# Optimization experiments

Measured on AMD Instinct MI355X. Metric: run time of the kernel, lower is better.

The kernel has to match this reference:

```python
"""Two-layer hybrid streaming-encoder trunk (Hymba-style parallel head groups).

Each layer: RMSNorm -> ONE combined input projection whose columns are split among
three token mixers that read the same normalised input:
  A) chunked softmax attention (U2 / streaming Conformer) over a 9-chunk key band
     (own chunk + 8 previous chunks) with a learned clipped relative-position bias,
  B) Mamba-2 SSD mixer (grouped B/C, causal depthwise conv on x/B/C, chunked scan,
     SiLU output gate with grouped gated RMSNorm),
  C) Conformer convolution module (GLU -> causal depthwise conv width 31 ->
     LayerNorm over channels -> swish),
 then concatenation over head groups -> ONE output projection -> residual add;
 then RMSNorm -> SwiGLU FFN -> residual add.  Final RMSNorm.

Input  x: (BATCH, SEQ, D_MODEL) float32.  Output: (BATCH, SEQ, D_MODEL).
"""
import math
import jax, jax.numpy as jnp
from jax import lax

D_MODEL = 1024
BATCH = 2
SEQ = 8192
DEPTH = 2

CHUNK = 64

A_HEADS = 4
A_HEAD_DIM = 64
A_DIM = A_HEADS * A_HEAD_DIM
LEFT_CHUNKS = 8
BAND = (LEFT_CHUNKS + 1) * CHUNK
MAX_REL = 128
N_REL = 2 * MAX_REL + 1

B_HEADS = 8
B_HEAD_DIM = 64
B_DIM = B_HEADS * B_HEAD_DIM
B_GROUPS = 2
B_STATE = 128
B_CONV = 4
XBC_DIM = B_DIM + 2 * B_GROUPS * B_STATE

C_DIM = 256
C_KERNEL = 31

D_MIX = A_DIM + B_DIM + C_DIM

OFF_Q = 0
OFF_K = OFF_Q + A_DIM
OFF_V = OFF_K + A_DIM
OFF_Z = OFF_V + A_DIM
OFF_XBC = OFF_Z + B_DIM
OFF_DT = OFF_XBC + XBC_DIM
OFF_GLU = OFF_DT + B_HEADS
N_IN = OFF_GLU + 2 * C_DIM

D_FF = int(math.ceil(8 * D_MODEL / 3 / 256) * 256)

EPS = 1e-6
NEG_INF = -1e30


def rms_norm(x, g):
    xf = x.astype(jnp.float32)
    y = xf * lax.rsqrt(jnp.mean(xf * xf, axis=-1, keepdims=True) + EPS)
    return (y * g.astype(jnp.float32)).astype(x.dtype)


def layer_norm(x, g, b):
    xf = x.astype(jnp.float32)
    mu = jnp.mean(xf, axis=-1, keepdims=True)
    var = jnp.mean(jnp.square(xf - mu), axis=-1, keepdims=True)
    y = (xf - mu) * lax.rsqrt(var + EPS)
    return (y * g.astype(jnp.float32) + b.astype(jnp.float32)).astype(x.dtype)


def causal_dwconv(x, w, b):
    """Causal depthwise conv over positions. x (B,S,C), w (K,C), b (C,)."""
    k, c = w.shape
    xp = jnp.pad(x, ((0, 0), (k - 1, 0), (0, 0)))
    y = lax.conv_general_dilated(
        xp, w.astype(x.dtype)[:, None, :], window_strides=(1,), padding="VALID",
        dimension_numbers=("NWC", "WIO", "NWC"), feature_group_count=c)
    return y + b.astype(x.dtype)


def chunked_rel_attention(q, k, v, rel_bias):
    """q,k,v (B,S,H,Dh); rel_bias (H, N_REL). Each chunk attends to itself + LEFT_CHUNKS previous chunks."""
    bsz, s, h, dh = q.shape
    nc = s // CHUNK
    qc = q.reshape(bsz, nc, CHUNK, h, dh)
    pad = ((0, 0), (LEFT_CHUNKS * CHUNK, 0), (0, 0), (0, 0))
    kp = jnp.pad(k, pad).reshape(bsz, nc + LEFT_CHUNKS, CHUNK, h, dh)
    vp = jnp.pad(v, pad).reshape(bsz, nc + LEFT_CHUNKS, CHUNK, h, dh)
    band_idx = jnp.arange(nc)[:, None] + jnp.arange(LEFT_CHUNKS + 1)[None, :]
    kb = kp[:, band_idx].reshape(bsz, nc, BAND, h, dh)
    vb = vp[:, band_idx].reshape(bsz, nc, BAND, h, dh)
    scores = jnp.einsum("bcqhd,bckhd->bhcqk", qc, kb).astype(jnp.float32) * (dh ** -0.5)
    qi = jnp.arange(CHUNK)
    kj = jnp.arange(BAND)
    rel = qi[:, None] + LEFT_CHUNKS * CHUNK - kj[None, :]
    rel = jnp.clip(rel, -MAX_REL, MAX_REL) + MAX_REL
    bias = rel_bias.astype(jnp.float32)[:, rel]
    valid = (jnp.arange(nc)[:, None] + kj[None, :] // CHUNK) >= LEFT_CHUNKS
    scores = scores + bias[None, :, None]
    scores = jnp.where(valid[None, None, :, None, :], scores, NEG_INF)
    p = jax.nn.softmax(scores, axis=-1).astype(v.dtype)
    o = jnp.einsum("bhcqk,bckhd->bcqhd", p, vb)
    return o.reshape(bsz, s, h * dh)


def ssd_scan(x, a, bm, cm):
    """Mamba-2 SSD chunked scan.
    x (B,S,H,P) dt-scaled input; a (B,S,H) log-decay dt*A; bm, cm (B,S,G,N).
    Returns y (B,S,H,P) float32."""
    bsz, s, h, p = x.shape
    nc = s // CHUNK
    rep = h // bm.shape[2]
    bh = jnp.repeat(bm, rep, axis=2).astype(jnp.float32)
    ch = jnp.repeat(cm, rep, axis=2).astype(jnp.float32)
    n = bh.shape[-1]
    xc = x.astype(jnp.float32).reshape(bsz, nc, CHUNK, h, p)
    bc = bh.reshape(bsz, nc, CHUNK, h, n)
    cc = ch.reshape(bsz, nc, CHUNK, h, n)
    ac = a.astype(jnp.float32).reshape(bsz, nc, CHUNK, h)
    a_cs = jnp.cumsum(ac, axis=2)
    causal = jnp.tril(jnp.ones((CHUNK, CHUNK), dtype=bool))[None, None, :, :, None]
    seg = a_cs[:, :, :, None, :] - a_cs[:, :, None, :, :]
    decay = jnp.exp(jnp.where(causal, seg, -jnp.inf))
    scores = jnp.einsum("bclhn,bcshn->bclsh", cc, bc) * decay
    y_diag = jnp.einsum("bclsh,bcshp->bclhp", scores, xc)
    decay_to_end = jnp.exp(a_cs[:, :, -1:, :] - a_cs)
    chunk_states = jnp.einsum("bclhn,bclh,bclhp->bchpn", bc, decay_to_end, xc)
    chunk_decay = jnp.exp(a_cs[:, :, -1, :])

    def step(state, inp):
        s_c, d_c = inp
        return state * d_c[..., None, None] + s_c, state

    init = jnp.zeros((bsz, h, p, n), dtype=chunk_states.dtype)
    _, prev = lax.scan(step, init, (jnp.moveaxis(chunk_states, 1, 0), jnp.moveaxis(chunk_decay, 1, 0)))
    prev = jnp.moveaxis(prev, 0, 1)
    y_off = jnp.einsum("bclhn,bchpn,bclh->bclhp", cc, prev, jnp.exp(a_cs))
    return (y_diag + y_off).reshape(bsz, s, h, p)


def ssd_mixer(z, xbc, dt_raw, conv_w, conv_b, dt_bias, a_log, d_skip, norm_g):
    bsz, s, _ = z.shape
    xbc = jax.nn.silu(causal_dwconv(xbc, conv_w, conv_b))
    xs = xbc[..., :B_DIM].reshape(bsz, s, B_HEADS, B_HEAD_DIM)
    bm = xbc[..., B_DIM:B_DIM + B_GROUPS * B_STATE].reshape(bsz, s, B_GROUPS, B_STATE)
    cm = xbc[..., B_DIM + B_GROUPS * B_STATE:].reshape(bsz, s, B_GROUPS, B_STATE)
    dt = jax.nn.softplus(dt_raw.astype(jnp.float32) + dt_bias.astype(jnp.float32))
    a = -jnp.exp(a_log.astype(jnp.float32))
    y = ssd_scan(xs.astype(jnp.float32) * dt[..., None], dt * a, bm, cm)
    y = y + xs.astype(jnp.float32) * d_skip.astype(jnp.float32)[:, None]
    y = y.reshape(bsz, s, B_DIM) * jax.nn.silu(z.astype(jnp.float32))
    yg = y.reshape(bsz, s, B_GROUPS, B_DIM // B_GROUPS)
    yg = yg * lax.rsqrt(jnp.mean(yg * yg, axis=-1, keepdims=True) + EPS)
    y = yg.reshape(bsz, s, B_DIM) * norm_g.astype(jnp.float32)
    return y.astype(z.dtype)


def conformer_conv(u, dw_w, dw_b, ln_g, ln_b):
    """u (B,S,2*C_DIM) pointwise-projected input; returns (B,S,C_DIM).
    Final pointwise projection is the C_DIM-row block of the shared output projection."""
    a, g = jnp.split(u, 2, axis=-1)
    h = a * jax.nn.sigmoid(g)
    h = causal_dwconv(h, dw_w, dw_b)
    h = layer_norm(h, ln_g, ln_b)
    return jax.nn.silu(h)


def setup_inputs(seed: int = 0) -> dict:
    key = jax.random.key(seed)
    ks = jax.random.split(key, 24)
    f32 = jnp.float32
    L = DEPTH
    nrm = lambda k, shape, scale: jax.random.normal(k, shape, f32) * scale
    dt0 = jnp.exp(jax.random.uniform(ks[8], (L, B_HEADS), f32, math.log(1e-3), math.log(1e-1)))
    return {
        "x": nrm(ks[0], (BATCH, SEQ, D_MODEL), 1.0),
        "norm1_g": 1.0 + nrm(ks[1], (L, D_MODEL), 0.02),
        "w_in": nrm(ks[2], (L, D_MODEL, N_IN), D_MODEL ** -0.5),
        "attn_rel_bias": nrm(ks[3], (L, A_HEADS, N_REL), 0.5),
        "ssm_conv_w": nrm(ks[4], (L, B_CONV, XBC_DIM), B_CONV ** -0.5),
        "ssm_conv_b": nrm(ks[5], (L, XBC_DIM), 0.02),
        "ssm_dt_bias": dt0 + jnp.log(-jnp.expm1(-dt0)),
        "ssm_a_log": jnp.log(jax.random.uniform(ks[6], (L, B_HEADS), f32, 1.0, 16.0)),
        "ssm_d": 1.0 + nrm(ks[7], (L, B_HEADS), 0.1),
        "ssm_norm_g": 1.0 + nrm(ks[9], (L, B_DIM), 0.02),
        "conv_dw_w": nrm(ks[10], (L, C_KERNEL, C_DIM), C_KERNEL ** -0.5),
        "conv_dw_b": nrm(ks[11], (L, C_DIM), 0.02),
        "conv_ln_g": 1.0 + nrm(ks[12], (L, C_DIM), 0.02),
        "conv_ln_b": nrm(ks[13], (L, C_DIM), 0.02),
        "w_out": nrm(ks[14], (L, D_MIX, D_MODEL), D_MIX ** -0.5),
        "norm2_g": 1.0 + nrm(ks[15], (L, D_MODEL), 0.02),
        "ffn_w_gate": nrm(ks[16], (L, D_MODEL, D_FF), D_MODEL ** -0.5),
        "ffn_w_up": nrm(ks[17], (L, D_MODEL, D_FF), D_MODEL ** -0.5),
        "ffn_w_down": nrm(ks[18], (L, D_FF, D_MODEL), D_FF ** -0.5),
        "final_norm_g": 1.0 + nrm(ks[19], (D_MODEL,), 0.02),
    }


def reference(x, norm1_g, w_in, attn_rel_bias, ssm_conv_w, ssm_conv_b, ssm_dt_bias,
              ssm_a_log, ssm_d, ssm_norm_g, conv_dw_w, conv_dw_b, conv_ln_g, conv_ln_b,
              w_out, norm2_g, ffn_w_gate, ffn_w_up, ffn_w_down, final_norm_g):
    bsz, s, _ = x.shape
    for l in range(DEPTH):
        h = rms_norm(x, norm1_g[l])
        proj = h @ w_in[l]
        q = proj[..., OFF_Q:OFF_K].reshape(bsz, s, A_HEADS, A_HEAD_DIM)
        k = proj[..., OFF_K:OFF_V].reshape(bsz, s, A_HEADS, A_HEAD_DIM)
        v = proj[..., OFF_V:OFF_Z].reshape(bsz, s, A_HEADS, A_HEAD_DIM)
        out_a = chunked_rel_attention(q, k, v, attn_rel_bias[l])
        out_b = ssd_mixer(proj[..., OFF_Z:OFF_XBC], proj[..., OFF_XBC:OFF_DT],
                          proj[..., OFF_DT:OFF_GLU], ssm_conv_w[l], ssm_conv_b[l],
                          ssm_dt_bias[l], ssm_a_log[l], ssm_d[l], ssm_norm_g[l])
        out_c = conformer_conv(proj[..., OFF_GLU:N_IN], conv_dw_w[l], conv_dw_b[l],
                               conv_ln_g[l], conv_ln_b[l])
        mix = jnp.concatenate([out_a, out_b, out_c], axis=-1)
        x = x + mix @ w_out[l]
        h = rms_norm(x, norm2_g[l])
        x = x + (jax.nn.silu(h @ ffn_w_gate[l]) * (h @ ffn_w_up[l])) @ ffn_w_down[l]
    return rms_norm(x, final_norm_g)
```

## Files before the change

kernel.hip:

```cpp
#include <hip/hip_runtime.h>
#include <hip/hip_cooperative_groups.h>
#include <cstdio>
#include <cstdint>
namespace cg = cooperative_groups;
namespace pg8 {
#define PG8_LAS __attribute__((address_space(3)))
typedef unsigned short bf16_t;
typedef short bf16x8 __attribute__((ext_vector_type(8)));
typedef float f32x4 __attribute__((ext_vector_type(4)));
typedef unsigned u32x4 __attribute__((ext_vector_type(4)));
constexpr int BM = 256, BK = 64, HALF = 128, HTB = HALF * BK * 2  , STAGE_BYTES = 8 * HTB, NXCD = 8, WGM = 8;

__host__ __device__ __forceinline__ int lds_byte(int r, int c) { const int st = (r >> 4) * 2 + (c >> 5), rr = r & 15, cc = c & 31, ob = rr * 64 + cc * 2; return st * 1024 + (ob ^ (((ob >> 9) & 1) << 5)); }
__host__ __device__ __forceinline__ void stage_rc(int b, int& R, int& C) { const int st = b / 1024, sb = b % 1024, swz = sb ^ (((sb >> 9) & 1) << 5); R = (st >> 1) * 16 + swz / 64; C = (st & 1) * 32 + (swz % 64) / 2; }
__host__ __device__ __forceinline__ int perm32(int rho) { const int n = rho >> 4, i = rho & 15; return 8 * (i >> 2) + 4 * n + (i & 3); }

struct Unit { int pm, pn, idx; };
struct Gemm { const bf16_t* A; const bf16_t* Bt; int M, N, K; };

struct StaticOrder {
    int nM, nN, nwg, G, c;
    __host__ __device__ void init(int M, int N, int G_, int c_) { nM = M / BM; nN = N / BM; nwg = nM * nN; G = G_; c = c_; }
    __host__ __device__ bool next(int i, Unit& u) const {
        const long L = (long)i * G + c; if (L >= nwg) return false; u.idx = i;
// ... 263 lines not shown

template <class T> __device__ __forceinline__ T* launder(T* p) { asm volatile("" : "+s"(p)); return p; }
struct Args { const float* in[20]; float* out; unsigned char* ws; int ph_lo, ph_hi, coop, pad; };
struct Ctx {
    LAS unsigned char* lds; int tid, lane, wave, bid, nblk;
    const float* in[20]; float* out;
    bf16 *Win, *Wout, *Wgu, *Wdn, *xb, *mix, *states, *proj;
    float *ssq, *dtraw, *cdecay;
};

struct P0Item { const float* W; const float* gain; bf16* WT; int nsrc, col, valid, K, drow, k0; };
__device__ __forceinline__ P0Item p0_decode(const Ctx& C, int it) {
    constexpr int I_IN = 16 * 96, I_OUT = 16 * 32, I_GU = 16 * 176, I_DN = 44 * 32, I_L = I_IN + I_OUT + I_GU + I_DN;
    P0Item P; const int l = it / I_L; int r = it % I_L;
    if (r < I_IN) {
        const int kb = r / 96, n0 = 32 * (r % 96);
        int col, valid;
        if (n0 < 2304) { col = n0; valid = 32; } else if (n0 < 2816) { col = n0 + 8; valid = 32; } else if (n0 == 2816) { col = 2304; valid = 8; } else { col = 0; valid = 0; }
        P.W = C.in[2] + (size_t)l * 1024 * 2824; P.nsrc = 2824; P.col = col; P.valid = valid; P.gain = C.in[1] + l * 1024; P.K = 1024; P.WT = C.Win + (size_t)l * 3072 * 1024; P.drow = n0; P.k0 = 64 * kb;
        return P;
    }
    r -= I_IN;
    if (r < I_OUT) { const int kb = r / 32, n0 = 32 * (r % 32);
        P.W = C.in[14] + (size_t)l * 1024 * 1024; P.nsrc = 1024; P.col = n0; P.valid = 32; P.gain = nullptr; P.K = 1024; P.WT = C.Wout + (size_t)l * 1024 * 1024; P.drow = n0; P.k0 = 64 * kb; return P; }
    r -= I_OUT;
    if (r < I_GU) { const int kb = r / 176, n0 = 32 * (r % 176); const int t = n0 >> 8, hs = (n0 >> 7) & 1, i = n0 & 127;
        P.W = (hs ? C.in[17] : C.in[16]) + (size_t)l * 1024 * 2816; P.nsrc = 2816; P.col = 128 * t + i; P.valid = 32; P.gain = C.in[15] + l * 1024; P.K = 1024; P.WT = C.Wgu + (size_t)l * 5632 * 1024; P.drow = n0; P.k0 = 64 * kb; return P; }
    r -= I_GU;
    { const int kb = r / 32, n0 = 32 * (r % 32);
        P.W = C.in[18] + (size_t)l * 2816 * 1024; P.nsrc = 1024; P.col = n0; P.valid = 32; P.gain = nullptr; P.K = 2816; P.WT = C.Wdn + (size_t)l * 1024 * 2816; P.drow = n0; P.k0 = 64 * kb; return P; }
}
__device__ __forceinline__ void p0_load(const P0Item& P, float (&wv)[32], int lane) {
    const int c31 = lane & 31;
#pragma unroll
    for (int i = 0; i < 32; ++i) { const int kk = 2 * i + (lane >> 5); wv[i] = (c31 < P.valid) ? __builtin_nontemporal_load(P.W + (size_t)(P.k0 + kk) * P.nsrc + P.col + c31) : 0.f; }
}
__device__ __forceinline__ void p0_finish(const P0Item& P, float (&wv)[32], LAS float* scr, int lane) {
    const int c31 = lane & 31;
    if (P.gain) {
#pragma unroll
        for (int i = 0; i < 32; ++i) wv[i] *= P.gain[P.k0 + 2 * i + (lane >> 5)];
    }
#pragma unroll
    for (int i = 0; i < 32; ++i) scr[(2 * i + (lane >> 5)) * 33 + c31] = wv[i];
    const int c = lane & 7;
#pragma unroll
    for (int j = 0; j < 4; ++j) {
        const int n = (lane >> 3) + 8 * j; const LAS float* s = scr + (8 * c) * 33 + n;
        u32x4 o; o.x = pk2(s[0 * 33], s[1 * 33]); o.y = pk2(s[2 * 33], s[3 * 33]); o.z = pk2(s[4 * 33], s[5 * 33]); o.w = pk2(s[6 * 33], s[7 * 33]);
        *(u32x4*)(P.WT + (size_t)(P.drow + n) * P.K + P.k0 + 8 * c) = o;
    }
}
__device__ __forceinline__ void p0_convert(const Ctx& C, int it_begin, int it_end, int gw, int NGW, LAS float* scr, int lane) {
#pragma unroll 1
    for (int it = it_begin + gw; it < it_end; it += NGW) {
        float wa[32];
        const P0Item pa = p0_decode(C, it);
        p0_load(pa, wa, lane);
        p0_finish(pa, wa, scr, lane);
    }
}
constexpr int P0_FIRST = 16 * 96;
constexpr int P0_SPLIT = (16 * 96 + 16 * 32 + 16 * 176 + 44 * 32) + 16 * 96;
constexpr int P0_ALL = 2 * (16 * 96 + 16 * 32 + 16 * 176 + 44 * 32);
#ifndef M1P
#define M1P 7
#endif
__device__ __forceinline__ void ssd_dt_acs(const Ctx& C, int layer, int ck, LAS float* sDT, LAS float* sACS, LAS float* sW, bool has_w, int lane, int wave) {
    const int h = wave, t0 = ck * 64;
    const float raw = C.dtraw[(size_t)(t0 + lane) * 8 + h] + C.in[6][layer * 8 + h];
    const float dt = fmaxf(raw, 0.f) + log1pf(expf(-fabsf(raw)));
    const float av = -expf(C.in[7][layer * 8 + h]) * dt;
    float cs = av;
#pragma unroll
    for (int o = 1; o < 64; o <<= 1) { const float v = __int_as_float(__builtin_amdgcn_ds_bpermute(((lane - o) & 63) << 2, __float_as_int(cs))); if (lane >= o) cs += v; }
    const float aend = __int_as_float(__builtin_amdgcn_readlane(__float_as_int(cs), 63));
    sDT[h * 64 + lane] = dt; sACS[h * 64 + lane] = cs;
    if (has_w) { sW[h * 64 + lane] = dt * expf(aend - cs); if (lane == 63) C.cdecay[ck * 8 + h] = expf(cs); }
}

__device__ __forceinline__ void mix1_phase(const Ctx& C, int layer) {
    LAS float* sDT = (LAS float*)(C.lds); LAS float* sACS = (LAS float*)(C.lds + 2048); LAS float* sW = (LAS float*)(C.lds + 4096);
    LAS bf16* sT = (LAS bf16*)(C.lds + 8192);
    LAS float* sBias = (LAS float*)(C.lds + 122880);
    for (int i = C.tid; i < 4 * 257; i += 512) sBias[i] = C.in[3][layer * 4 * 257 + i] * LOG2E;
    for (int ck = ((C.nblk & 7) == 0 ? (C.bid & 7) * (C.nblk >> 3) + (C.bid >> 3) : C.bid); ck < NCHUNK; ck += C.nblk) {
        int tid = C.tid; asm volatile("" : "+v"(tid));
        const int lane = tid & 63, wave = __builtin_amdgcn_readfirstlane(tid >> 6), fr = lane & 15, fq = lane >> 4;
        const int cin = ck & 127, t0 = ck * 64; const bool first = (cin == 0);
        const float* cw = launder(C.in[4]) + (size_t)layer * 4 * 1024; const float* cb = launder(C.in[5]) + layer * 1024;
        ssd_dt_acs(C, layer, ck, sDT, sACS, sW, true, lane, wave);
        __syncthreads();
        if (tid < 384) {
            const int ch0 = 2 * tid;
            const f32x2 w0 = *(const f32x2*)(cw + 0 * 1024 + ch0), w1 = *(const f32x2*)(cw + 1 * 1024 + ch0), w2 = *(const f32x2*)(cw + 2 * 1024 + ch0), w3 = *(const f32x2*)(cw + 3 * 1024 + ch0);
            const f32x2 bb = *(const f32x2*)(cb + ch0);
            const unsigned* src = (const unsigned*)(C.proj + (size_t)t0 * NPROJ + PJ_XBC + ch0);
            f32x2 xm3 = {0.f, 0.f}, xm2 = {0.f, 0.f}, xm1 = {0.f, 0.f};
            if (!first) { const unsigned a = src[-3 * (NPROJ / 2)], b = src[-2 * (NPROJ / 2)], c = src[-1 * (NPROJ / 2)];
                xm3 = (f32x2){bflo(a), bfhi(a)}; xm2 = (f32x2){bflo(b), bfhi(b)}; xm1 = (f32x2){bflo(c), bfhi(c)}; }
            const int hh = ch0 >> 6; const bool isx = ch0 < 512;
#pragma unroll 1
            for (int l0 = 0; l0 < 64; l0 += 16) {
            unsigned uu[16];
#pragma unroll
            for (int i = 0; i < 16; ++i) uu[i] = src[(l0 + i) * (NPROJ / 2)];
#pragma unroll
            for (int li = 0; li < 16; li += 2) {
                const int l = l0 + li;
                const unsigned ua = uu[li], ub = uu[li + 1];
                const f32x2 xa = {bflo(ua), bfhi(ua)}, xc = {bflo(ub), bfhi(ub)};
                f32x2 ya = bb + w0 * xm3 + w1 * xm2 + w2 * xm1 + w3 * xa;
                f32x2 yb = bb + w0 * xm2 + w1 * xm1 + w2 * xa + w3 * xc;
                xm3 = xm1; xm2 = xa; xm1 = xc;
                ya.x = fsilu(ya.x); ya.y = fsilu(ya.y); yb.x = fsilu(yb.x); yb.y = fsilu(yb.y);
                if (isx) { const float wa = sW[hh * 64 + l], wb = sW[hh * 64 + l + 1]; ya = ya * wa; yb = yb * wb; }
                *(LAS unsigned*)(sT + ch0 * 72 + l) = pk2(ya.x, yb.x);
                *(LAS unsigned*)(sT + (ch0 + 1) * 72 + l) = pk2(ya.y, yb.y);
            }
            }
        }
        __syncthreads();
        if (M1P & 1) {
            const int h = wave, g = h >> 2;
            bf16x8 xf[4][2];
#pragma unroll
            for (int pt = 0; pt < 4; ++pt)
#pragma unroll
                for (int ks = 0; ks < 2; ++ks) xf[pt][ks] = *(const LAS bf16x8*)(sT + (h * 64 + 16 * pt + fr) * 72 + 32 * ks + 8 * fq);
            bf16* st = C.states + (size_t)(ck * 8 + h) * 64 * 128;
#pragma unroll 1
            for (int nt = 0; nt < 8; ++nt) {
                bf16x8 bfr[2];
#pragma unroll
                for (int ks = 0; ks < 2; ++ks) bfr[ks] = *(const LAS bf16x8*)(sT + (512 + g * 128 + 16 * nt + fr) * 72 + 32 * ks + 8 * fq);
#pragma unroll
                for (int pt = 0; pt < 4; ++pt) {
                    f32x4 acc = {0.f, 0.f, 0.f, 0.f};
#pragma unroll
                    for (int ks = 0; ks < 2; ++ks) acc = mfma16(bfr[ks], xf[pt][ks], acc);
                    u32x2 w; w.x = pk2(acc[0], acc[1]); w.y = pk2(acc[2], acc[3]);
                    *(u32x2*)(st + (16 * pt + fr) * 128 + 16 * nt + 4 * fq) = w;
                }
            }
        }
        __syncthreads();
        if (M1P & 2) {
            LAS bf16* G = (LAS bf16*)(C.lds + 8192);
            LAS float* CO = (LAS float*)(C.lds + 8192 + 48128);
            const int c = tid & 255, half = tid >> 8;
#pragma unroll
            for (int it = 0; it < 6; ++it) {
                const int u = tid + 512 * it, r = u >> 5, c8 = u & 31;
                if (u < 94 * 32) {
                    u32x4 o = {0u, 0u, 0u, 0u};
                    if (!(first && r < 30)) {
                        const bf16* p = C.proj + (size_t)(t0 - 30 + r) * NPROJ + PJ_GLU + 8 * c8;
                        const u32x4 av = *(const u32x4*)p, gv = *(const u32x4*)(p + 256);
#pragma unroll
                        for (int e = 0; e < 4; ++e) o[e] = pk2(bflo(av[e]) * fsigmoid(bflo(gv[e])), bfhi(av[e]) * fsigmoid(bfhi(gv[e])));
                    }
                    *(LAS u32x4*)(G + r * 256 + 8 * c8) = o;
                }
            }
            __syncthreads();
            {
                const float* dww = launder(C.in[10]) + (size_t)layer * 31 * 256 + c;
                float w[31];
#pragma unroll
                for (int k = 0; k < 31; ++k) w[k] = dww[k * 256];
                const float bias = launder(C.in[11])[layer * 256 + c];
#pragma unroll 1
                for (int grp = 0; grp < 4; ++grp) {
                    float o[8];
#pragma unroll
                    for (int i = 0; i < 8; ++i) o[i] = bias;
                    const LAS bf16* gp = G + (half * 32 + grp * 8) * 256 + c;
#pragma unroll
                    for (int r = 0; r < 38; ++r) {
                        const float v = bf2f(gp[r * 256]);
#pragma unroll
                        for (int i = 0; i < 8; ++i) { const int k = r - i; if (k >= 0 && k <= 30) o[i] += w[k] * v; }
                    }
#pragma unroll
                    for (int i = 0; i < 8; ++i) CO[(half * 32 + grp * 8 + i) * 256 + c] = o[i];
                }
            }
            __syncthreads();
            {
                const f32x4 lg = *((const f32x4*)(launder(C.in[12]) + layer * 256) + lane), lb = *((const f32x4*)(launder(C.in[13]) + layer * 256) + lane);
#pragma unroll 2
                for (int i = 0; i < 8; ++i) {
                    const int l = wave * 8 + i;
                    const f32x4 v = *((const LAS f32x4*)(CO + l * 256) + lane);
                    const float s = wave_sum((v[0] + v[1]) + (v[2] + v[3]), lane);
                    const float mu = s * (1.f / 256.f);
                    const f32x4 d = v - mu;
                    const float s2 = wave_sum((d[0] * d[0] + d[1] * d[1]) + (d[2] * d[2] + d[3] * d[3]), lane);
                    const float rstd = 1.0f / sqrtf(s2 * (1.f / 256.f) + 1e-6f);
                    const f32x4 y = d * rstd * lg + lb;
                    u32x2 w; w.x = pk2(fsilu(y[0]), fsilu(y[1])); w.y = pk2(fsilu(y[2]), fsilu(y[3]));
                    *((u32x2*)(C.mix + (size_t)(t0 + l) * DM + MX_C) + lane) = w;
                }
            }
        }
        __syncthreads();
        if (M1P & 4) {
            LAS bf16* sK = (LAS bf16*)(C.lds + 8192);
            LAS bf16* sV = (LAS bf16*)(C.lds + 8192 + 33792);
            const int h = wave >> 1, qh = wave & 1, q4 = (lane & 15) >> 2, p4 = lane & 3;
            bf16x8 qf[2][2];
#pragma unroll
            for (int qt = 0; qt < 2; ++qt)
#pragma unroll
                for (int ks = 0; ks < 2; ++ks) qf[qt][ks] = *(const bf16x8*)(C.proj + (size_t)(t0 + 32 * qh + 16 * qt + fr) * NPROJ + PJ_Q + h * 64 + 32 * ks + 8 * fq);
            float mrun[2] = {-1e30f, -1e30f}, lsum[2] = {0.f, 0.f};
            f32x4 oacc[4][2];
#pragma unroll
            for (int dt = 0; dt < 4; ++dt)
#pragma unroll
                for (int qt = 0; qt < 2; ++qt) oacc[dt][qt] = (f32x4){0.f, 0.f, 0.f, 0.f};
            const int jmin = cin >= 8 ? 0 : 8 - cin;
            u32x4 kreg[4], vreg[4];
#define ATT_LOAD(jj) do { const bf16* base_ = C.proj + (size_t)(t0 + ((jj) - 8) * 64) * NPROJ; _Pragma("unroll") for (int i = 0; i < 4; ++i) { const int u = tid + 512 * i, row = u >> 5, c8 = u & 31; \
                kreg[i] = *(const u32x4*)(base_ + (size_t)row * NPROJ + PJ_K + 8 * c8); vreg[i] = *(const u32x4*)(base_ + (size_t)row * NPROJ + PJ_V + 8 * c8); } } while (0)
            ATT_LOAD(jmin);
            for (int j = jmin; j <= 8; ++j) {
#pragma unroll
                for (int i = 0; i < 4; ++i) { const int u = tid + 512 * i, row = u >> 5, c8 = u & 31;
                    *(LAS u32x4*)(sK + row * 264 + 8 * c8) = kreg[i]; *(LAS u32x4*)(sV + row * 264 + 8 * c8) = vreg[i]; }
                __syncthreads();
                if (j < 8) ATT_LOAD(j + 1);
                f32x4 st[4][2];
#pragma unroll
                for (int kt = 0; kt < 4; ++kt) {
                    bf16x8 kf[2];
#pragma unroll
                    for (int ks = 0; ks < 2; ++ks) kf[ks] = *(const LAS bf16x8*)(sK + (16 * kt + fr) * 264 + h * 64 + 32 * ks + 8 * fq);
#pragma unroll
                    for (int qt = 0; qt < 2; ++qt) { f32x4 acc = {0.f, 0.f, 0.f, 0.f};
#pragma unroll
                        for (int ks = 0; ks < 2; ++ks) acc = mfma16(kf[ks], qf[qt][ks], acc);
                        st[kt][qt] = acc; }
                }
                if (j >= 6) {
#pragma unroll
                    for (int kt = 0; kt < 4; ++kt)
#pragma unroll
                        for (int qt = 0; qt < 2; ++qt)
#pragma unroll
                            for (int e = 0; e < 4; ++e) {
                                const int rel = (32 * qh + 16 * qt + fr) + 512 - 64 * j - (16 * kt + 4 * fq + e);
                                const int idx = (rel < -128 ? -128 : (rel > 128 ? 128 : rel)) + 128;
                                st[kt][qt][e] += sBias[h * 257 + idx];
                            }
                } else {
                    const float bc = sBias[h * 257 + 256];
#pragma unroll
                    for (int kt = 0; kt < 4; ++kt)
#pragma unroll
                        for (int qt = 0; qt < 2; ++qt) st[kt][qt] = st[kt][qt] + bc;
                }
#pragma unroll
                for (int qt = 0; qt < 2; ++qt) {
                    float mx = -1e30f;
#pragma unroll
                    for (int kt = 0; kt < 4; ++kt)
#pragma unroll
                        for (int e = 0; e < 4; ++e) mx = fmaxf(mx, st[kt][qt][e]);
                    mx = fmaxf(mx, shflx(mx, 16, lane)); mx = fmaxf(mx, shflx(mx, 32, lane));
                    const float mnew = fmaxf(mrun[qt], mx), alpha = __builtin_amdgcn_exp2f(mrun[qt] - mnew);
                    mrun[qt] = mnew;
                    float ps = 0.f;
#pragma unroll
                    for (int kt = 0; kt < 4; ++kt)
#pragma unroll
                        for (int e = 0; e < 4; ++e) { const float p = __builtin_amdgcn_exp2f(st[kt][qt][e] - mnew); st[kt][qt][e] = p; ps += p; }
                    lsum[qt] = lsum[qt] * alpha + ps;
#pragma unroll
                    for (int dt = 0; dt < 4; ++dt) oacc[dt][qt] = oacc[dt][qt] * alpha;
                }
                bf16x8 pf[2][2];
#pragma unroll
                for (int s2 = 0; s2 < 2; ++s2)
#pragma unroll
                    for (int qt = 0; qt < 2; ++qt) {
                        u32x4 w; w.x = pk2(st[2 * s2][qt][0], st[2 * s2][qt][1]); w.y = pk2(st[2 * s2][qt][2], st[2 * s2][qt][3]);
                        w.z = pk2(st[2 * s2 + 1][qt][0], st[2 * s2 + 1][qt][1]); w.w = pk2(st[2 * s2 + 1][qt][2], st[2 * s2 + 1][qt][3]);
                        pf[s2][qt] = __builtin_bit_cast(bf16x8, w);
                    }
#pragma unroll
                for (int dt = 0; dt < 4; ++dt)
#pragma unroll
                    for (int s2 = 0; s2 < 2; ++s2) {
                        const s16x4 lo = __builtin_amdgcn_ds_read_tr16_b64_v4i16((LAS s16x4*)(sV + (32 * s2 + 4 * fq + q4) * 264 + h * 64 + 16 * dt + 4 * p4));
                        const s16x4 hi = __builtin_amdgcn_ds_read_tr16_b64_v4i16((LAS s16x4*)(sV + (32 * s2 + 16 + 4 * fq + q4) * 264 + h * 64 + 16 * dt + 4 * p4));
                        const bf16x8 vf = __builtin_shufflevector(lo, hi, 0, 1, 2, 3, 4, 5, 6, 7);
#pragma unroll
                        for (int qt = 0; qt < 2; ++qt) oacc[dt][qt] = mfma16(vf, pf[s2][qt], oacc[dt][qt]);
                    }
                __syncthreads();
            }
#undef ATT_LOAD
#pragma unroll
            for (int qt = 0; qt < 2; ++qt) {
                float l = lsum[qt]; l += shflx(l, 16, lane); l += shflx(l, 32, lane);
                const float inv = 1.0f / l;
                bf16* op = C.mix + (size_t)(t0 + 32 * qh + 16 * qt + fr) * DM + MX_A + h * 64 + 4 * fq;
#pragma unroll
                for (int dt = 0; dt < 4; ++dt) { u32x2 w; w.x = pk2(oacc[dt][qt][0] * inv, oacc[dt][qt][1] * inv); w.y = pk2(oacc[dt][qt][2] * inv, oacc[dt][qt][3] * inv);
                    *(u32x2*)(op + 16 * dt) = w; }
            }
        }
        __syncthreads();
    }
}

__device__ __forceinline__ void aux_phase(const Ctx& C, int mode, int layer) {
    int cb = 0, ce = 0, gw = 0, ngw = 1;
    if (mode == 0) {
        const int NGW = C.nblk * 8; gw = C.bid * 8 + C.wave; const int lane = C.lane;
        const float* x = C.in[0];
    for (int row0 = gw * 2; row0 < M; row0 += NGW * 2) {
        f32x4 v[2][4];
#pragma unroll
        for (int r = 0; r < 2; ++r)
#pragma unroll
            for (int j = 0; j < 4; ++j) v[r][j] = __builtin_nontemporal_load((const f32x4*)(x + (size_t)(row0 + r) * DM) + lane + 64 * j);
#pragma unroll
        for (int r = 0; r < 2; ++r) {
            float s = 0.f;
#pragma unroll
            for (int j = 0; j < 4; ++j) s += (v[r][j][0] * v[r][j][0] + v[r][j][1] * v[r][j][1]) + (v[r][j][2] * v[r][j][2] + v[r][j][3] * v[r][j][3]);
            s = wave_sum(s, lane);
            u32x2* o = (u32x2*)(C.xb + (size_t)(row0 + r) * DM) + lane;
#pragma unroll
            for (int j = 0; j < 4; ++j) { u32x2 w; w.x = pk2(v[r][j][0], v[r][j][1]); w.y = pk2(v[r][j][2], v[r][j][3]); o[64 * j] = w; }
            if (lane < 16) C.ssq[(size_t)(row0 + r) * 16 + lane] = (lane == 0) ? s : 0.f;
        }
    }

        cb = 0; ce = P0_FIRST; ngw = NGW;
    } else if (C.tid < 256) {
        for (int gt = C.bid * 256 + C.tid; gt < 65536; gt += C.nblk * 256) {
            const int b = gt >> 15, e2 = gt & 32767, h = __builtin_amdgcn_readfirstlane(e2 >> 12);
            const unsigned* p = (const unsigned*)C.states + (size_t)b * 128 * 32768 + e2;
            unsigned* q = (unsigned*)C.states + (size_t)b * 128 * 32768 + e2;
            const float* cd = C.cdecay + __builtin_amdgcn_readfirstlane(b) * 128 * 8 + h;
            float s0 = 0.f, s1 = 0.f;
#pragma unroll 1
            for (int c0 = 0; c0 < 128; c0 += 16) {
                unsigned u[16];
#pragma unroll
                for (int i = 0; i < 16; ++i) u[i] = __builtin_nontemporal_load(p + (size_t)(c0 + i) * 32768);
#pragma unroll
                for (int i = 0; i < 16; ++i) { const float d = cd[(c0 + i) * 8]; q[(size_t)(c0 + i) * 32768] = pk2(s0, s1); s0 = s0 * d + bflo(u[i]); s1 = s1 * d + bfhi(u[i]); }
            }
        }
    } else { cb = layer == 0 ? P0_FIRST : P0_SPLIT; ce = layer == 0 ? P0_SPLIT : P0_ALL; gw = C.bid * 4 + (C.wave - 4); ngw = C.nblk * 4; }
    if (ce > cb) p0_convert(C, cb, ce, gw, ngw, (LAS float*)(C.lds + C.wave * 8448), C.lane);
}

__device__ __forceinline__ void mix3_phase(const Ctx& C, int layer) {
    LAS float* sDT = (LAS float*)(C.lds); LAS float* sACS = (LAS float*)(C.lds + 2048); LAS float* sPART = (LAS float*)(C.lds + 4096);
    LAS bf16* sC = (LAS bf16*)(C.lds + 8192);
    LAS bf16* sB = (LAS bf16*)(C.lds + 41984);
    LAS float* sCB = (LAS float*)(C.lds + 41984);
    LAS bf16* sXT = (LAS bf16*)(C.lds + 75776);
    for (int ck = ((C.nblk & 7) == 0 ? (C.bid & 7) * (C.nblk >> 3) + (C.bid >> 3) : C.bid); ck < NCHUNK; ck += C.nblk) {
        int tid = C.tid; asm volatile("" : "+v"(tid));
        const int lane = tid & 63, wave = __builtin_amdgcn_readfirstlane(tid >> 6), fr = lane & 15, fq = lane >> 4;
        const int cin = ck & 127, t0 = ck * 64; const bool first = (cin == 0);
        const float* cw = launder(C.in[4]) + (size_t)layer * 4 * 1024; const float* cb = launder(C.in[5]) + layer * 1024;
        ssd_dt_acs(C, layer, ck, sDT, sACS, sPART, false, lane, wave);
        {
            const int ch0 = 2 * tid;
            const f32x2 w0 = *(const f32x2*)(cw + 0 * 1024 + ch0), w1 = *(const f32x2*)(cw + 1 * 1024 + ch0), w2 = *(const f32x2*)(cw + 2 * 1024 + ch0), w3 = *(const f32x2*)(cw + 3 * 1024 + ch0);
            const f32x2 bb = *(const f32x2*)(cb + ch0);
            const unsigned* src = (const unsigned*)(C.proj + (size_t)t0 * NPROJ + PJ_XBC + ch0);
            f32x2 xm3 = {0.f, 0.f}, xm2 = {0.f, 0.f}, xm1 = {0.f, 0.f};
            if (!first) { const unsigned a = src[-3 * (NPROJ / 2)], b = src[-2 * (NPROJ / 2)], c = src[-1 * (NPROJ / 2)];
                xm3 = (f32x2){bflo(a), bfhi(a)}; xm2 = (f32x2){bflo(b), bfhi(b)}; xm1 = (f32x2){bflo(c), bfhi(c)}; }
            LAS bf16* nat = (ch0 < 768) ? (sB + (ch0 - 512)) : (sC + (ch0 - 768));
#pragma unroll 1
            for (int l0 = 0; l0 < 64; l0 += 16) {
            unsigned uu[16];
#pragma unroll
            for (int i = 0; i < 16; ++i) uu[i] = src[(l0 + i) * (NPROJ / 2)];
#pragma unroll
            for (int li = 0; li < 16; li += 2) {
                const int l = l0 + li;
                const unsigned ua = uu[li], ub = uu[li + 1];
                const f32x2 xa = {bflo(ua), bfhi(ua)}, xc = {bflo(ub), bfhi(ub)};
                f32x2 ya = bb + w0 * xm3 + w1 * xm2 + w2 * xm1 + w3 * xa;
                f32x2 yb = bb + w0 * xm2 + w1 * xm1 + w2 * xa + w3 * xc;
                xm3 = xm1; xm2 = xa; xm1 = xc;
                ya.x = fsilu(ya.x); ya.y = fsilu(ya.y); yb.x = fsilu(yb.x); yb.y = fsilu(yb.y);
                if (ch0 < 512) {
                    *(LAS unsigned*)(sXT + ch0 * 72 + l) = pk2(ya.x, yb.x);
                    *(LAS unsigned*)(sXT + (ch0 + 1) * 72 + l) = pk2(ya.y, yb.y);
                } else {
                    *(LAS unsigned*)(nat + l * 264) = pk2(ya.x, ya.y);
                    *(LAS unsigned*)(nat + (l + 1) * 264) = pk2(yb.x, yb.y);
                }
            }
            }
        }
        __syncthreads();
        {
            const int g = wave >> 2, lt = wave & 3;
            f32x4 acc[4];
#pragma unroll
            for (int st = 0; st < 4; ++st) acc[st] = (f32x4){0.f, 0.f, 0.f, 0.f};
#pragma unroll
            for (int ks = 0; ks < 4; ++ks) {
                const bf16x8 af = *(const LAS bf16x8*)(sC + (16 * lt + fr) * 264 + g * 128 + 32 * ks + 8 * fq);
#pragma unroll
                for (int st = 0; st < 4; ++st) { const bf16x8 bfr = *(const LAS bf16x8*)(sB + (16 * st + fr) * 264 + g * 128 + 32 * ks + 8 * fq); acc[st] = mfma16(af, bfr, acc[st]); }
            }
            __syncthreads();
#pragma unroll
            for (int st = 0; st < 4; ++st)
#pragma unroll
                for (int e = 0; e < 4; ++e) sCB[(g * 64 + 16 * lt + 4 * fq + e) * 66 + 16 * st + fr] = acc[st][e];
        }
        __syncthreads();
        {
            const int h = wave, g = h >> 2;
            f32x4 acc[4][4];
#pragma unroll
            for (int lt = 0; lt < 4; ++lt)
#pragma unroll
                for (int pt = 0; pt < 4; ++pt) acc[lt][pt] = (f32x4){0.f, 0.f, 0.f, 0.f};
            const bf16* prev = C.states + (size_t)(ck * 8 + h) * 64 * 128;
#pragma unroll
            for (int ks = 0; ks < 4; ++ks) {
                bf16x8 cf[4];
#pragma unroll
                for (int lt = 0; lt < 4; ++lt) cf[lt] = *(const LAS bf16x8*)(sC + (16 * lt + fr) * 264 + g * 128 + 32 * ks + 8 * fq);
#pragma unroll
                for (int pt = 0; pt < 4; ++pt) {
                    const bf16x8 pfr = *(const bf16x8*)(prev + (16 * pt + fr) * 128 + 32 * ks + 8 * fq);
#pragma unroll
// ... 137 lines not shown

__device__ __forceinline__ void xcd_barrier(const XcdBarrier& b) {
    asm volatile("s_waitcnt vmcnt(0)" ::: "memory");
    __syncthreads();
    if (threadIdx.x == 0) {
        unsigned* bar = b.bar;
        __builtin_amdgcn_s_waitcnt(0);
        unsigned nloc = b.st[0], nx = b.st[1];
        if (nloc == 0u) { xcd_barrier_complete(bar, b.x, nloc, nx); b.st[0] = nloc; b.st[1] = nx; }
        const unsigned old = xb_add(&bar[XB_XSUB(b.x)], 1u);
        const unsigned gen = old / nloc;
        if (old + 1u == (gen + 1u) * nloc) {
            __builtin_amdgcn_fence(__ATOMIC_RELEASE, "agent");
            asm volatile("s_waitcnt vmcnt(0)" ::: "memory");
            const unsigned og = xb_add(&bar[XB_TOP], 1u);
            const unsigned tg = og / nx;
            if (og + 1u == (tg + 1u) * nx) xb_add(&bar[XB_TOPGEN], 1u);
            else XB_SPIN(xb_ld(&bar[XB_TOPGEN]) == tg, bar);
            __builtin_amdgcn_fence(__ATOMIC_ACQUIRE, "agent");
            xb_add(&bar[XB_XGEN(b.x)], 1u);
            asm volatile("s_waitcnt vmcnt(0)" ::: "memory");
        } else {
            XB_SPIN(xb_ld(&bar[XB_XGEN(b.x)]) == gen, bar);
            __builtin_amdgcn_fence(__ATOMIC_ACQUIRE, "agent");
            asm volatile("s_waitcnt vmcnt(0)" ::: "memory");
        }
    }
    __syncthreads();
}

#ifndef PHMASK
#define PHMASK 0x1ff
#endif
#define PHEN(x) (((PHMASK) >> (x)) & 1)
#define CAS __attribute__((address_space(4)))
__device__ __forceinline__ Ctx make_ctx(const CAS Args* ap, LAS unsigned char* lds, int tidv, int bid, int nblk) {
    Ctx C; C.bid = bid; C.nblk = nblk;
    C.lds = lds; C.tid = tidv; C.lane = tidv & 63; C.wave = __builtin_amdgcn_readfirstlane(tidv >> 6);
#pragma unroll
    for (int i = 0; i < 20; ++i) C.in[i] = ap->in[i];
    C.out = ap->out;
    unsigned char* ws = ap->ws;
    C.Win = (bf16*)(ws + WS_WIN); C.Wout = (bf16*)(ws + WS_WOUT); C.Wgu = (bf16*)(ws + WS_WGU); C.Wdn = (bf16*)(ws + WS_WDN);
    C.xb = (bf16*)(ws + WS_XB); C.mix = (bf16*)(ws + WS_MIX); C.states = (bf16*)(ws + WS_ST); C.proj = (bf16*)(ws + WS_PROJ);
    C.ssq = (float*)(ws + WS_SSQ); C.dtraw = (float*)(ws + WS_DT); C.cdecay = (float*)(ws + WS_CD);
    return C;
}
__global__ void __launch_bounds__(512, 2) fwd_kernel(Args a_unused) {
    extern __shared__ __attribute__((aligned(16))) unsigned char lds_raw[];
    cg::grid_group grid = cg::this_grid();
    LAS unsigned char* lds = (LAS unsigned char*)lds_raw;
    const CAS Args* ap0 = (const CAS Args*)__builtin_amdgcn_kernarg_segment_ptr();
    const int ph_lo = ap0->ph_lo, ph_hi = ap0->ph_hi, coop = ap0->coop;
    volatile LAS unsigned* MISC = (volatile LAS unsigned*)(lds + LDS_BYTES - 64);
    if (threadIdx.x < 16) MISC[threadIdx.x] = 0u;
    __syncthreads();
    unsigned* barw = (unsigned*)(ap0->ws);
    XcdBarrier bar; bar.bar = barw; bar.x = 0; bar.st = MISC;
    if (coop) bar = xcd_barrier_post(barw, MISC);
    for (int ph = ph_lo; ph < ph_hi; ++ph) {
        const CAS Args* ap = ap0; asm volatile("" : "+s"(ap));
        int tidv = threadIdx.x; asm volatile("" : "+v"(tidv));
        int bid = blockIdx.x, nblk = gridDim.x; asm volatile("" : "+s"(bid), "+s"(nblk));
        if (ph == NPHASES - 1) { if (PHEN(8)) { const Ctx C = make_ctx(ap, lds, tidv, bid, nblk); final_phase(C); } }
        else {
            const int l = (ph == 0) ? 0 : (ph - 1) / 7, t = (ph == 0) ? 2 : (ph - 1) % 7;
            if (t == 0 || t >= 4) { if (PHEN(1)) {
                const Ctx C = make_ctx(ap, lds, tidv, bid, nblk);
                pg8::Gemm g; int N;
                pg8::EpiAny E; E.e0 = pg8::EpiInProj{C.proj, C.dtraw, (const LAS float*)(lds + 131072)}; E.e1 = pg8::EpiResid{(l == 0 && t == 4) ? C.in[0] : (const float*)nullptr, C.xb, C.ssq}; E.e2 = pg8::EpiGateUp{C.proj, (const LAS float*)(lds + 131072)};
                if (t == 0)      { g = pg8::Gemm{C.xb, C.Win + (size_t)l * 3072 * 1024, M, 3072, 1024}; N = 3072; E.mode = 0; }
                else if (t == 4) { g = pg8::Gemm{C.mix, C.Wout + (size_t)l * 1024 * 1024, M, 1024, 1024}; N = 1024; E.mode = 1; }
                else if (t == 5) { g = pg8::Gemm{C.xb, C.Wgu + (size_t)l * 5632 * 1024, M, 5632, 1024}; N = 5632; E.mode = 2; }
                else             { g = pg8::Gemm{C.proj, C.Wdn + (size_t)l * 1024 * 2816, M, 1024, 2816}; N = 1024; E.mode = 1; }
                pg8::StaticOrder S; S.init(M, N, nblk, bid);
                LAS float* rsl = (LAS float*)(lds + 131072);
                if (E.mode != 1) {
                    pg8::Unit uu;
                    for (int i = 0; i < 16 && S.next(i, uu); ++i) if (tidv < 256) rsl[i * 256 + tidv] = pg8::rstd_of(C.ssq, uu.pm * 256 + tidv);
                    __syncthreads();
                }
                pg8::gemm_phase<pg8::EpiAny, pg8::StaticOrder, true, true>(lds, g, S, E, tidv); }
            } else if (t == 1) { if (PHEN(2)) { const Ctx C = make_ctx(ap, lds, tidv, bid, nblk); mix1_phase(C, l); } }
            else if (t == 2) { if (PHEN(3)) { const Ctx C = make_ctx(ap, lds, tidv, bid, nblk); aux_phase(C, ph == 0 ? 0 : 1, l); } }
            else { if (PHEN(4)) { const Ctx C = make_ctx(ap, lds, tidv, bid, nblk); mix3_phase(C, l); } }
        }
        if (ph + 1 < ph_hi && coop) {
            if (coop == 2) grid.sync();
            xcd_barrier(bar);
        }
    }
}

#ifndef MK_MULTI
#define MK_MULTI 0
#endif
extern "C" void kernel_launch(void* const* d_in, const int* in_sizes, int n_in, void* d_out, int out_size, void* d_ws, size_t ws_size, hipStream_t stream) {
    static int grid = 0;
    if (grid == 0) {
        if (n_in != 20 || out_size != M * DM || ws_size < WS_END) { fprintf(stderr, "kernel_launch: unexpected shapes (n_in %d out %d ws %zu)\n", n_in, out_size, ws_size); grid = -1; return; }
        int dev = 0, cus = 0, per_cu = 0;
        hipGetDevice(&dev); hipDeviceGetAttribute(&cus, hipDeviceAttributeMultiprocessorCount, dev);
        if (hipFuncSetAttribute((const void*)fwd_kernel, hipFuncAttributeMaxDynamicSharedMemorySize, LDS_BYTES) != hipSuccess) { fprintf(stderr, "kernel_launch: hipFuncSetAttribute failed\n"); grid = -1; return; }
        if (hipOccupancyMaxActiveBlocksPerMultiprocessor(&per_cu, (const void*)fwd_kernel, 512, LDS_BYTES) != hipSuccess || per_cu < 1) { fprintf(stderr, "kernel_launch: occupancy query gave %d\n", per_cu); per_cu = 1; (void)hipGetLastError(); }
        grid = cus * per_cu; if (grid > 256) grid = 256;
    }
    if (grid < 0) return;
    Args a{};
    for (int i = 0; i < 20; ++i) a.in[i] = (const float*)d_in[i];
    a.out = (float*)d_out; a.ws = (unsigned char*)d_ws;
#if MK_MULTI
    a.coop = 0;
    for (int ph = 0; ph < NPHASES; ++ph) { a.ph_lo = ph; a.ph_hi = ph + 1; hipLaunchKernelGGL(fwd_kernel, dim3(grid), dim3(512), LDS_BYTES, stream, a); }
#else
    a.coop = 1; a.ph_lo = 0; a.ph_hi = NPHASES;
    if (hipMemsetAsync(d_ws, 0, 32768, stream) != hipSuccess) { fprintf(stderr, "kernel_launch: hipMemsetAsync failed\n"); return; }
    void* args[] = {&a};
    hipError_t e = hipLaunchCooperativeKernel((const void*)fwd_kernel, dim3(grid), dim3(512), args, LDS_BYTES, stream);
    if (e != hipSuccess) fprintf(stderr, "kernel_launch: cooperative launch failed: %s (grid %d)\n", hipGetErrorString(e), grid);
#endif
}
```

Measured before the change: 1.177 ms.

## Move chunked attention into scan phase and interleave state scan and weight conversion

The banded attention is moved out of the mix1 phase into a new combined phase that also runs the inter-chunk SSD state scan and the weight transpose/convert work. Those background loads are issued between attention KV tiles and consumed after the MFMA work, so their memory latency is hidden behind attention compute. Any leftover scan or convert items are drained afterwards. This cuts the memory-bound scan/convert phase's exposed time but raises register pressure and couples the two workloads' schedules.

After: 1.116 ms. 1.06x faster.

```diff
diff --git a/kernel.hip b/kernel.hip
--- a/kernel.hip
+++ b/kernel.hip
@@ -369,8 +369,6 @@
 __device__ __forceinline__ void mix1_phase(const Ctx& C, int layer) {
     LAS float* sDT = (LAS float*)(C.lds); LAS float* sACS = (LAS float*)(C.lds + 2048); LAS float* sW = (LAS float*)(C.lds + 4096);
     LAS bf16* sT = (LAS bf16*)(C.lds + 8192);
-    LAS float* sBias = (LAS float*)(C.lds + 122880);
-    for (int i = C.tid; i < 4 * 257; i += 512) sBias[i] = C.in[3][layer * 4 * 257 + i] * LOG2E;
     for (int ck = ((C.nblk & 7) == 0 ? (C.bid & 7) * (C.nblk >> 3) + (C.bid >> 3) : C.bid); ck < NCHUNK; ck += C.nblk) {
         int tid = C.tid; asm volatile("" : "+v"(tid));
         const int lane = tid & 63, wave = __builtin_amdgcn_readfirstlane(tid >> 6), fr = lane & 15, fq = lane >> 4;
@@ -492,7 +490,73 @@
             }
         }
         __syncthreads();
-        if (M1P & 4) {
+        __syncthreads();
+    }
+}
+
+__device__ __forceinline__ void aux_phase(const Ctx& C, int mode, int layer) {
+    int cb = 0, ce = 0, gw = 0, ngw = 1;
+    if (mode == 0) {
+        const int NGW = C.nblk * 8; gw = C.bid * 8 + C.wave; const int lane = C.lane;
+        const float* x = C.in[0];
+    for (int row0 = gw * 2; row0 < M; row0 += NGW * 2) {
+        f32x4 v[2][4];
+#pragma unroll
+        for (int r = 0; r < 2; ++r)
+#pragma unroll
+            for (int j = 0; j < 4; ++j) v[r][j] = __builtin_nontemporal_load((const f32x4*)(x + (size_t)(row0 + r) * DM) + lane + 64 * j);
+#pragma unroll
+        for (int r = 0; r < 2; ++r) {
+            float s = 0.f;
+#pragma unroll
+            for (int j = 0; j < 4; ++j) s += (v[r][j][0] * v[r][j][0] + v[r][j][1] * v[r][j][1]) + (v[r][j][2] * v[r][j][2] + v[r][j][3] * v[r][j][3]);
+            s = wave_sum(s, lane);
+            u32x2* o = (u32x2*)(C.xb + (size_t)(row0 + r) * DM) + lane;
+#pragma unroll
+            for (int j = 0; j < 4; ++j) { u32x2 w; w.x = pk2(v[r][j][0], v[r][j][1]); w.y = pk2(v[r][j][2], v[r][j][3]); o[64 * j] = w; }
+            if (lane < 16) C.ssq[(size_t)(row0 + r) * 16 + lane] = (lane == 0) ? s : 0.f;
+        }
+    }
+
+        cb = 0; ce = P0_FIRST; ngw = NGW;
+    }
+    if (ce > cb) p0_convert(C, cb, ce, gw, ngw, (LAS float*)(C.lds + C.wave * 8448), C.lane);
+}
+
+
+__device__ __forceinline__ void scanatt_phase(const Ctx& C, int layer) {
+    LAS float* sBias = (LAS float*)(C.lds + 143360);
+    for (int i = C.tid; i < 4 * 257; i += 512) sBias[i] = C.in[3][layer * 4 * 257 + i] * LOG2E;
+    const bool scanner = C.tid < 256;
+    const int gt0 = C.bid * 256 + (C.tid & 255);
+    const int sb_ = gt0 >> 15, se2 = gt0 & 32767;
+    unsigned* sp = (unsigned*)C.states + (size_t)(sb_ & 1) * 128 * 32768 + se2;
+    const float* scd = C.cdecay + (sb_ & 1) * 128 * 8 + (se2 >> 12);
+    float s0 = 0.f, s1 = 0.f; int sc0 = (scanner && gt0 < 65536) ? 0 : 128;
+    const int cve2 = 2 * (layer == 0 ? P0_SPLIT : P0_ALL), cngw2 = C.nblk * 4;
+    int cit2 = scanner ? cve2 : 2 * (layer == 0 ? P0_FIRST : P0_SPLIT) + C.bid * 4 + (C.wave - 4);
+    LAS float* scr = (LAS float*)(C.lds + 75776 + (C.wave & 3) * 8448);
+    P0Item pa = p0_decode(C, 0); int k0h = 0;
+    unsigned fb[16]; bool pend = false;
+#define BG_ISSUE() do { if (scanner) { if (sc0 < 128) { _Pragma("unroll") for (int i_ = 0; i_ < 16; ++i_) fb[i_] = __builtin_nontemporal_load(sp + (size_t)(sc0 + i_) * 32768); pend = true; } } \
+        else if (cit2 < cve2) { pa = p0_decode(C, cit2 >> 1); k0h = pa.k0 + 32 * (cit2 & 1); const int c31_ = C.lane & 31; \
+            _Pragma("unroll") for (int i_ = 0; i_ < 16; ++i_) { const int kk_ = 2 * i_ + (C.lane >> 5); fb[i_] = (c31_ < pa.valid) ? __float_as_uint(__builtin_nontemporal_load(pa.W + (size_t)(k0h + kk_) * pa.nsrc + pa.col + c31_)) : 0u; } \
+            pend = true; } } while (0)
+#define BG_CONSUME() do { if (pend) { if (scanner) { _Pragma("unroll") for (int i_ = 0; i_ < 16; ++i_) { const float d_ = scd[(sc0 + i_) * 8]; sp[(size_t)(sc0 + i_) * 32768] = pk2(s0, s1); \
+                const unsigned u_ = fb[i_]; s0 = s0 * d_ + bflo(u_); s1 = s1 * d_ + bfhi(u_); } sc0 += 16; } \
+            else { const int c31_ = C.lane & 31; \
+                _Pragma("unroll") for (int i_ = 0; i_ < 16; ++i_) { const int kk_ = 2 * i_ + (C.lane >> 5); float v_ = __uint_as_float(fb[i_]); if (pa.gain) v_ *= pa.gain[k0h + kk_]; scr[kk_ * 33 + c31_] = v_; } \
+                const int c_ = C.lane & 3; \
+                _Pragma("unroll") for (int j_ = 0; j_ < 2; ++j_) { const int n_ = (C.lane >> 2) + 16 * j_; const LAS float* s_ = scr + (8 * c_) * 33 + n_; \
+                    u32x4 o_; o_.x = pk2(s_[0 * 33], s_[1 * 33]); o_.y = pk2(s_[2 * 33], s_[3 * 33]); o_.z = pk2(s_[4 * 33], s_[5 * 33]); o_.w = pk2(s_[6 * 33], s_[7 * 33]); \
+                    *(u32x4*)(pa.WT + (size_t)(pa.drow + n_) * pa.K + k0h + 8 * c_) = o_; } \
+                cit2 += cngw2; } \
+            pend = false; } } while (0)
+    for (int ck = ((C.nblk & 7) == 0 ? (C.bid & 7) * (C.nblk >> 3) + (C.bid >> 3) : C.bid); ck < NCHUNK; ck += C.nblk) {
+        int tid = C.tid; asm volatile("" : "+v"(tid));
+        const int lane = tid & 63, wave = __builtin_amdgcn_readfirstlane(tid >> 6), fr = lane & 15, fq = lane >> 4;
+        const int cin = ck & 127, t0 = ck * 64;
+        {
             LAS bf16* sK = (LAS bf16*)(C.lds + 8192);
             LAS bf16* sV = (LAS bf16*)(C.lds + 8192 + 33792);
             const int h = wave >> 1, qh = wave & 1, q4 = (lane & 15) >> 2, p4 = lane & 3;
@@ -518,6 +582,7 @@
                     *(LAS u32x4*)(sK + row * 264 + 8 * c8) = kreg[i]; *(LAS u32x4*)(sV + row * 264 + 8 * c8) = vreg[i]; }
                 __syncthreads();
                 if (j < 8) ATT_LOAD(j + 1);
+                BG_ISSUE();
                 f32x4 st[4][2];
 #pragma unroll
                 for (int kt = 0; kt < 4; ++kt) {
@@ -586,6 +651,7 @@
 #pragma unroll
                         for (int qt = 0; qt < 2; ++qt) oacc[dt][qt] = mfma16(vf, pf[s2][qt], oacc[dt][qt]);
                     }
+                BG_CONSUME();
                 __syncthreads();
             }
 #undef ATT_LOAD
@@ -601,51 +667,17 @@
         }
         __syncthreads();
     }
-}
-
-__device__ __forceinline__ void aux_phase(const Ctx& C, int mode, int layer) {
-    int cb = 0, ce = 0, gw = 0, ngw = 1;
-    if (mode == 0) {
-        const int NGW = C.nblk * 8; gw = C.bid * 8 + C.wave; const int lane = C.lane;
-        const float* x = C.in[0];
-    for (int row0 = gw * 2; row0 < M; row0 += NGW * 2) {
-        f32x4 v[2][4];
-#pragma unroll
-        for (int r = 0; r < 2; ++r)
-#pragma unroll
-            for (int j = 0; j < 4; ++j) v[r][j] = __builtin_nontemporal_load((const f32x4*)(x + (size_t)(row0 + r) * DM) + lane + 64 * j);
-#pragma unroll
-        for (int r = 0; r < 2; ++r) {
-            float s = 0.f;
-#pragma unroll
-            for (int j = 0; j < 4; ++j) s += (v[r][j][0] * v[r][j][0] + v[r][j][1] * v[r][j][1]) + (v[r][j][2] * v[r][j][2] + v[r][j][3] * v[r][j][3]);
-            s = wave_sum(s, lane);
-            u32x2* o = (u32x2*)(C.xb + (size_t)(row0 + r) * DM) + lane;
-#pragma unroll
-            for (int j = 0; j < 4; ++j) { u32x2 w; w.x = pk2(v[r][j][0], v[r][j][1]); w.y = pk2(v[r][j][2], v[r][j][3]); o[64 * j] = w; }
-            if (lane < 16) C.ssq[(size_t)(row0 + r) * 16 + lane] = (lane == 0) ? s : 0.f;
-        }
-    }
-
-        cb = 0; ce = P0_FIRST; ngw = NGW;
-    } else if (C.tid < 256) {
-        for (int gt = C.bid * 256 + C.tid; gt < 65536; gt += C.nblk * 256) {
-            const int b = gt >> 15, e2 = gt & 32767, h = __builtin_amdgcn_readfirstlane(e2 >> 12);
-            const unsigned* p = (const unsigned*)C.states + (size_t)b * 128 * 32768 + e2;
-            unsigned* q = (unsigned*)C.states + (size_t)b * 128 * 32768 + e2;
-            const float* cd = C.cdecay + __builtin_amdgcn_readfirstlane(b) * 128 * 8 + h;
-            float s0 = 0.f, s1 = 0.f;
+    while (sc0 < 128 || cit2 < cve2) { BG_ISSUE(); BG_CONSUME(); }
+#undef BG_ISSUE
+#undef BG_CONSUME
+    if (scanner)
+        for (int gt = gt0 + C.nblk * 256; gt < 65536; gt += C.nblk * 256) {
+            const int b = gt >> 15, e2 = gt & 32767;
+            unsigned* q = (unsigned*)C.states + (size_t)b * 128 * 32768 + e2; const float* cd = C.cdecay + b * 128 * 8 + (e2 >> 12);
+            float t0_ = 0.f, t1_ = 0.f;
 #pragma unroll 1
-            for (int c0 = 0; c0 < 128; c0 += 16) {
-                unsigned u[16];
-#pragma unroll
-                for (int i = 0; i < 16; ++i) u[i] = __builtin_nontemporal_load(p + (size_t)(c0 + i) * 32768);
-#pragma unroll
-                for (int i = 0; i < 16; ++i) { const float d = cd[(c0 + i) * 8]; q[(size_t)(c0 + i) * 32768] = pk2(s0, s1); s0 = s0 * d + bflo(u[i]); s1 = s1 * d + bfhi(u[i]); }
-            }
-        }
-    } else { cb = layer == 0 ? P0_FIRST : P0_SPLIT; ce = layer == 0 ? P0_SPLIT : P0_ALL; gw = C.bid * 4 + (C.wave - 4); ngw = C.nblk * 4; }
-    if (ce > cb) p0_convert(C, cb, ce, gw, ngw, (LAS float*)(C.lds + C.wave * 8448), C.lane);
+            for (int c = 0; c < 128; ++c) { const unsigned u = q[(size_t)c * 32768]; const float d = cd[c * 8]; q[(size_t)c * 32768] = pk2(t0_, t1_); t0_ = t0_ * d + bflo(u); t1_ = t1_ * d + bfhi(u); }
+        }
 }
 
 __device__ __forceinline__ void mix3_phase(const Ctx& C, int layer) {
@@ -949,7 +981,7 @@
                 }
                 pg8::gemm_phase<pg8::EpiAny, pg8::StaticOrder, true, true>(lds, g, S, E, tidv); }
             } else if (t == 1) { if (PHEN(2)) { const Ctx C = make_ctx(ap, lds, tidv, bid, nblk); mix1_phase(C, l); } }
-            else if (t == 2) { if (PHEN(3)) { const Ctx C = make_ctx(ap, lds, tidv, bid, nblk); aux_phase(C, ph == 0 ? 0 : 1, l); } }
+            else if (t == 2) { if (PHEN(3)) { const Ctx C = make_ctx(ap, lds, tidv, bid, nblk); if (ph == 0) aux_phase(C, 0, l); else scanatt_phase(C, l); } }
             else { if (PHEN(4)) { const Ctx C = make_ctx(ap, lds, tidv, bid, nblk); mix3_phase(C, l); } }
         }
         if (ph + 1 < ph_hi && coop) {
```
